# Performance work log

Measured on AMD Instinct MI355X. Metric: run time of the kernel, lower is better.

The kernel has to match this reference:

```python
"""Two-layer interleaved hybrid streaming-encoder trunk.

Layer i uses token mixer (i mod 2): layer 0 = stick-breaking attention (no positional
encoding, strictly per-frame causal), layer 1 = differential attention (rotary, block-causal
chunk mask, CHUNK = 64). Every layer is wrapped in a Conformer-style macaron pair of
half-step SwiGLU FFNs:
    x = x + 1/2 * FFN_a(RMSNorm(x))
    x = x + Mixer_i(RMSNorm(x))
    x = x + 1/2 * FFN_b(RMSNorm(x))
followed by one final RMSNorm.

Inputs : x (BATCH, SEQ, D_MODEL) float32 plus learned parameters (see setup_inputs).
Output : (BATCH, SEQ, D_MODEL).
"""
import math
import jax, jax.numpy as jnp
from jax import lax

D_MODEL = 1024
BATCH = 8
SEQ = 2048
DEPTH = 2

CHUNK = 64
Q_BLOCK = 128
N_MIXERS = 2
SB_HEADS = 16
SB_HEAD_DIM = D_MODEL // SB_HEADS
DIFF_HEADS = 8
DIFF_QK_DIM = D_MODEL // (2 * DIFF_HEADS)
DIFF_V_DIM = 2 * DIFF_QK_DIM
D_FF = 2816
ROPE_THETA = 10000.0
RMS_EPS = 1e-6
N_SB = (DEPTH + 1) // 2
N_DIFF = DEPTH // 2


def _rms_norm(x, g):
    xf = x.astype(jnp.float32)
    y = xf * lax.rsqrt(jnp.mean(xf * xf, axis=-1, keepdims=True) + RMS_EPS)
    return (y * g.astype(jnp.float32)).astype(x.dtype)


def _swiglu_ffn(h, w_in, w_out):
    gu = h @ w_in
    g, u = jnp.split(gu, 2, axis=-1)
    return (jax.nn.silu(g) * u) @ w_out


def _rope(x, pos):
    d = x.shape[-1]
    half = d // 2
    inv_freq = ROPE_THETA ** (-jnp.arange(half, dtype=jnp.float32) / half)
    ang = pos.astype(jnp.float32)[:, None] * inv_freq[None, :]
    cos, sin = jnp.cos(ang), jnp.sin(ang)
    xf = x.astype(jnp.float32)
    x1, x2 = xf[..., :half], xf[..., half:]
    out = jnp.concatenate([x1 * cos - x2 * sin, x2 * cos + x1 * sin], axis=-1)
    return out.astype(x.dtype)


def _stick_breaking_mixer(h, w_qkv, w_o):
    """Stick-breaking attention: A[t,s] = beta_ts * prod_{s<j<t}(1 - beta_tj), s < t."""
    B, S, D = h.shape
    qkv = (h @ w_qkv).reshape(B, S, 3, SB_HEADS, SB_HEAD_DIM)
    qkv = jnp.transpose(qkv, (2, 0, 3, 1, 4))
    q, k, v = qkv[0], qkv[1], qkv[2]
    scale = 1.0 / math.sqrt(SB_HEAD_DIM)
    outs = []
    for blk in range(S // Q_BLOCK):
        q0 = blk * Q_BLOCK
        kend = q0 + Q_BLOCK
        qb = q[:, :, q0:kend]
        kb, vb = k[:, :, :kend], v[:, :, :kend]
        z = jnp.einsum('bhqd,bhkd->bhqk', qb, kb).astype(jnp.float32) * scale
        qpos = q0 + jnp.arange(Q_BLOCK)
        kpos = jnp.arange(kend)
        strict = kpos[None, :] < qpos[:, None]
        log_1m = jnp.where(strict, -jax.nn.softplus(z), 0.0)
        suffix = lax.cumsum(log_1m, axis=3, reverse=True) - log_1m
        log_a = jax.nn.log_sigmoid(z) + suffix
        a = jnp.where(strict, jnp.exp(log_a), 0.0)
        outs.append(jnp.einsum('bhqk,bhkd->bhqd', a, vb.astype(jnp.float32)))
    o = jnp.concatenate(outs, axis=2).astype(h.dtype)
    o = jnp.transpose(o, (0, 2, 1, 3)).reshape(B, S, D)
    return o @ w_o


def _diff_attention_mixer(h, w_qkv, w_o, lam_params, subln_g, layer_idx):
    """Differential attention: (softmax(Q1K1^T) - lambda softmax(Q2K2^T)) V, chunk-causal."""
    B, S, D = h.shape
    lambda_init = 0.8 - 0.6 * math.exp(-0.3 * (layer_idx - 1))
    qk_w = DIFF_HEADS * 2 * DIFF_QK_DIM
    proj = h @ w_qkv
    q = proj[..., :qk_w].reshape(B, S, DIFF_HEADS, 2, DIFF_QK_DIM)
    k = proj[..., qk_w:2 * qk_w].reshape(B, S, DIFF_HEADS, 2, DIFF_QK_DIM)
    v = proj[..., 2 * qk_w:].reshape(B, S, DIFF_HEADS, DIFF_V_DIM)
    q = jnp.transpose(q, (3, 0, 2, 1, 4))
    k = jnp.transpose(k, (3, 0, 2, 1, 4))
    v = jnp.transpose(v, (0, 2, 1, 3))
    pos = jnp.arange(S)
    q1, q2 = _rope(q[0], pos), _rope(q[1], pos)
    k1, k2 = _rope(k[0], pos), _rope(k[1], pos)
    lp = lam_params.astype(jnp.float32)
    lam = jnp.exp(jnp.sum(lp[0] * lp[1])) - jnp.exp(jnp.sum(lp[2] * lp[3])) + lambda_init
    scale = 1.0 / math.sqrt(DIFF_QK_DIM)
    outs = []
    for blk in range(S // Q_BLOCK):
        q0 = blk * Q_BLOCK
        kend = q0 + Q_BLOCK
        qpos = q0 + jnp.arange(Q_BLOCK)
        kpos = jnp.arange(kend)
        mask = (kpos[None, :] // CHUNK) <= (qpos[:, None] // CHUNK)
        s1 = jnp.einsum('bhqd,bhkd->bhqk', q1[:, :, q0:kend], k1[:, :, :kend]).astype(jnp.float32) * scale
        s2 = jnp.einsum('bhqd,bhkd->bhqk', q2[:, :, q0:kend], k2[:, :, :kend]).astype(jnp.float32) * scale
        a1 = jax.nn.softmax(jnp.where(mask, s1, -jnp.inf), axis=-1)
        a2 = jax.nn.softmax(jnp.where(mask, s2, -jnp.inf), axis=-1)
        a = a1 - lam * a2
        outs.append(jnp.einsum('bhqk,bhkd->bhqd', a, v[:, :, :kend].astype(jnp.float32)))
    o = jnp.concatenate(outs, axis=2)
    o = o * lax.rsqrt(jnp.mean(o * o, axis=-1, keepdims=True) + RMS_EPS)
    o = o * subln_g.astype(jnp.float32) * (1.0 - lambda_init)
    o = jnp.transpose(o.astype(h.dtype), (0, 2, 1, 3)).reshape(B, S, DIFF_HEADS * DIFF_V_DIM)
    return o @ w_o


def setup_inputs(seed: int = 0) -> dict:
    key = jax.random.key(seed)
    ks = jax.random.split(key, 12)
    D, F = D_MODEL, D_FF
    x = jax.random.normal(ks[0], (BATCH, SEQ, D), jnp.float32)
    norm_gains = 1.0 + 0.02 * jax.random.normal(ks[1], (DEPTH, 3, D), jnp.float32)
    final_gain = 1.0 + 0.02 * jax.random.normal(ks[2], (D,), jnp.float32)
    ffn_w_in = jax.random.normal(ks[3], (DEPTH, 2, D, 2 * F), jnp.float32) * D ** -0.5
    ffn_w_out = jax.random.normal(ks[4], (DEPTH, 2, F, D), jnp.float32) * F ** -0.5
    sb_w_qkv = jax.random.normal(ks[5], (N_SB, D, 3 * D), jnp.float32) * D ** -0.5
    sb_w_o = jax.random.normal(ks[6], (N_SB, D, D), jnp.float32) * D ** -0.5
    diff_w_qkv = jax.random.normal(ks[7], (N_DIFF, D, 3 * D), jnp.float32) * D ** -0.5
    diff_w_o = jax.random.normal(ks[8], (N_DIFF, DIFF_HEADS * DIFF_V_DIM, D), jnp.float32) * D ** -0.5
    diff_lambda = 0.1 * jax.random.normal(ks[9], (N_DIFF, 4, DIFF_QK_DIM), jnp.float32)
    diff_subln = 1.0 + 0.02 * jax.random.normal(ks[10], (N_DIFF, DIFF_V_DIM), jnp.float32)
    return {"x": x, "norm_gains": norm_gains, "final_gain": final_gain,
            "ffn_w_in": ffn_w_in, "ffn_w_out": ffn_w_out,
            "sb_w_qkv": sb_w_qkv, "sb_w_o": sb_w_o,
            "diff_w_qkv": diff_w_qkv, "diff_w_o": diff_w_o,
            "diff_lambda": diff_lambda, "diff_subln": diff_subln}


def reference(x, norm_gains, final_gain, ffn_w_in, ffn_w_out, sb_w_qkv, sb_w_o,
              diff_w_qkv, diff_w_o, diff_lambda, diff_subln):
    h = x
    for i in range(DEPTH):
        h = h + 0.5 * _swiglu_ffn(_rms_norm(h, norm_gains[i, 0]), ffn_w_in[i, 0], ffn_w_out[i, 0])
        hn = _rms_norm(h, norm_gains[i, 1])
        j = i // N_MIXERS
        if i % N_MIXERS == 0:
            mix = _stick_breaking_mixer(hn, sb_w_qkv[j], sb_w_o[j])
        else:
            mix = _diff_attention_mixer(hn, diff_w_qkv[j], diff_w_o[j], diff_lambda[j],
                                        diff_subln[j], i + 1)
        h = h + mix
        h = h + 0.5 * _swiglu_ffn(_rms_norm(h, norm_gains[i, 2]), ffn_w_in[i, 1], ffn_w_out[i, 1])
    return _rms_norm(h, final_gain)
```

## Files before the change

kernel.hip:

```cpp
#include <hip/hip_runtime.h>
#include <hip/hip_cooperative_groups.h>
#include <cstdio>
#include <cstdint>
namespace cg = cooperative_groups;
namespace pg8 {
#define PG8_LAS __attribute__((address_space(3)))
typedef unsigned short bf16_t;
typedef short bf16x8 __attribute__((ext_vector_type(8)));
typedef float f32x4 __attribute__((ext_vector_type(4)));
typedef unsigned u32x4 __attribute__((ext_vector_type(4)));
constexpr int BM = 256, BK = 64, HALF = 128, HTB = HALF * BK * 2  , STAGE_BYTES = 8 * HTB, NXCD = 8, WGM = 8;

__host__ __device__ __forceinline__ int lds_byte(int r, int c) { const int st = (r >> 4) * 2 + (c >> 5), rr = r & 15, cc = c & 31, ob = rr * 64 + cc * 2; return st * 1024 + (ob ^ (((ob >> 9) & 1) << 5)); }
__host__ __device__ __forceinline__ void stage_rc(int b, int& R, int& C) { const int st = b / 1024, sb = b % 1024, swz = sb ^ (((sb >> 9) & 1) << 5); R = (st >> 1) * 16 + swz / 64; C = (st & 1) * 32 + (swz % 64) / 2; }
__host__ __device__ __forceinline__ int perm32(int rho) { const int n = rho >> 4, i = rho & 15; return 8 * (i >> 2) + 4 * n + (i & 3); }

struct Unit { int pm, pn; };
struct Gemm { const bf16_t* A; const bf16_t* Bt; int M, N, K; };

struct StaticOrder {
    int nM, nN, nwg, G, c;
    __host__ __device__ void init(int M, int N, int G_, int c_) { nM = M / BM; nN = N / BM; nwg = nM * nN; G = G_; c = c_; }
    __host__ __device__ bool next(int i, Unit& u) const {
        const long L = (long)i * G + c; if (L >= nwg) return false;
// ... 259 lines not shown
    if (mode == 2) { if (n < 2048) { const int d = n & 63; return (n & ~63) + (d < 32 ? 2 * d : 2 * (d - 32) + 1); } return n; }
    return n;
}
__device__ __forceinline__ void transpose_item(const float* W, int K, int N, bf16* WT, int mode, LAS float* scr, int item, int lane) {
    const int nblk = N / 32, kb = item / nblk, nb = item % nblk, k0 = 64 * kb, n0 = 32 * nb;
#pragma unroll 8
    for (int i = 0; i < 32; ++i) { const int kk = 2 * i + (lane >> 5); scr[kk * 33 + (lane & 31)] = W[(size_t)(k0 + kk) * N + n0 + (lane & 31)]; }
    asm volatile("s_waitcnt lgkmcnt(0)" ::: "memory");
    const int c = lane & 7;
#pragma unroll
    for (int j = 0; j < 4; ++j) { const int n = (lane >> 3) + 8 * j; const LAS float* s = scr + (8 * c) * 33 + n;
        v4u o; o.x = pk2(s[0 * 33], s[1 * 33]); o.y = pk2(s[2 * 33], s[3 * 33]); o.z = pk2(s[4 * 33], s[5 * 33]); o.w = pk2(s[6 * 33], s[7 * 33]);
        *(v4u*)(WT + (size_t)dst_row(mode, n0 + n) * K + k0 + 8 * c) = o; }
    asm volatile("s_waitcnt lgkmcnt(0)" ::: "memory");
}
__device__ __forceinline__ void prologue(const Args& a, LAS unsigned char* lds) {
    const int tid = tid_opaque(), lane = tid & 63, wave = tid >> 6; const int bid = bid_opaque();
    LAS float* scr = (LAS float*)(lds + wave * 16384);
    const int gw = bid * 8 + wave, NGW = gridDim.x * 8;
    unsigned char* ws = a.ws;
    for (int mi = 0; mi < 12; ++mi) {
        const float* W; bf16* WT; int K, N, mode;
        if (mi < 4) { W = a.w_in + (size_t)mi * DM * NUP; WT = (bf16*)(ws + WS_WIN) + (size_t)mi * NUP * DM; K = DM; N = NUP; mode = 1; }
        else if (mi < 8) { W = a.w_out + (size_t)(mi - 4) * FF * DM; WT = (bf16*)(ws + WS_WOUT) + (size_t)(mi - 4) * DM * FF; K = FF; N = DM; mode = 0; }
        else if (mi == 8) { W = a.sb_qkv; WT = (bf16*)(ws + WS_WQKV); K = DM; N = NQKV; mode = 0; }
        else if (mi == 9) { W = a.df_qkv; WT = (bf16*)(ws + WS_WQKV) + (size_t)NQKV * DM; K = DM; N = NQKV; mode = 2; }
        else if (mi == 10) { W = a.sb_o; WT = (bf16*)(ws + WS_WO); K = DM; N = DM; mode = 0; }
        else { W = a.df_o; WT = (bf16*)(ws + WS_WO) + (size_t)DM * DM; K = DM; N = DM; mode = 0; }
        const int nit = (K / 64) * (N / 32);
        for (int it = gw; it < nit; it += NGW) transpose_item(W, K, N, WT, mode, scr, it, lane);
    }
    float* ssq = (float*)(ws + WS_SSQ); bf16* XA = (bf16*)(ws + WS_XA);
    f32x4 gv[4];
#pragma unroll
    for (int j = 0; j < 4; ++j) gv[j] = *((const f32x4*)a.ng + lane + 64 * j);
    for (int m = gw; m < M; m += NGW) {
        const f32x4* xr = (const f32x4*)(a.x + (size_t)m * DM) + lane; f32x4 v[4]; float s = 0.f;
#pragma unroll
        for (int j = 0; j < 4; ++j) { v[j] = xr[64 * j]; s += (v[j][0] * v[j][0] + v[j][1] * v[j][1]) + (v[j][2] * v[j][2] + v[j][3] * v[j][3]); }
        s = wave_sum(s);
        if (lane == 0) ssq[m] = s;
        unsigned long long* o8 = (unsigned long long*)(XA + (size_t)m * DM) + lane;
#pragma unroll
        for (int j = 0; j < 4; ++j) { const f32x4 t = v[j] * gv[j]; o8[64 * j] = (unsigned long long)pk2(t[0], t[1]) | ((unsigned long long)pk2(t[2], t[3]) << 32); }
    }
    const int gt = bid * 512 + tid, NGT = gridDim.x * 512;
    for (int i = gt; i < 6 * M; i += NGT) ssq[M + i] = 0.f;
    float* rc = (float*)(ws + WS_ROPE); float* rsn = rc + 2048 * 32;
    for (int i = gt; i < 2048 * 32; i += NGT) { const int pos = i >> 5, fi = i & 31;
        const float inv = __builtin_amdgcn_exp2f(-(float)fi * (13.287712379549449f / 32.0f));
        const float ang = (float)pos * inv;
        const double rev = (double)ang * 0.15915494309189535; const float fr = (float)(rev - rint(rev));
        rc[i] = __builtin_amdgcn_cosf(fr); rsn[i] = __builtin_amdgcn_sinf(fr); }
}
__device__ __forceinline__ void final_norm(const Args& a) {
    const int tid = tid_opaque(), lane = tid & 63, wave = tid >> 6; const int bid = bid_opaque();
    const int gw = bid * 8 + wave, NGW = gridDim.x * 8;
    const float* ssq = (const float*)(a.ws + WS_SSQ) + 6 * M;
    f32x4 gv[4];
#pragma unroll
    for (int j = 0; j < 4; ++j) gv[j] = *((const f32x4*)a.fg + lane + 64 * j);
    for (int m = gw; m < M; m += NGW) { const float rs = pg8::rstd_of(ssq[m]); f32x4* xr = (f32x4*)(a.out + (size_t)m * DM) + lane;
#pragma unroll
        for (int j = 0; j < 4; ++j) xr[64 * j] = xr[64 * j] * rs * gv[j]; }
}

__device__ __forceinline__ void sb_attn_naive(const bf16* Q, const bf16* K, const bf16* V, bf16* O) {
    const int tidn = tid_opaque();
    for (int it = bid_opaque(); it < 512; it += gridDim.x) {
        const int bh = it & 127, qb = 3 - (it >> 7), b = bh >> 4, h = bh & 15;
        const int t = qb * 512 + tidn;
        const uint4* qp = (const uint4*)(Q + ((size_t)(b * SEQ + t)) * DM + h * 64);
        float q[64], o[64];
#pragma unroll
        for (int j = 0; j < 8; ++j) { const uint4 w = qp[j]; q[8 * j] = bflo(w.x); q[8 * j + 1] = bfhi(w.x); q[8 * j + 2] = bflo(w.y); q[8 * j + 3] = bfhi(w.y); q[8 * j + 4] = bflo(w.z); q[8 * j + 5] = bfhi(w.z); q[8 * j + 6] = bflo(w.w); q[8 * j + 7] = bfhi(w.w); }
#pragma unroll
        for (int d = 0; d < 64; ++d) o[d] = 0.f;
        float R = 0.f;
        for (int s = qb * 512 + 511; s >= 0; --s) {
            const uint4* kp = (const uint4*)(K + ((size_t)(b * SEQ + s)) * DM + h * 64);
            float z = 0.f;
#pragma unroll
            for (int j = 0; j < 8; ++j) { const uint4 w = kp[j]; z += q[8 * j] * bflo(w.x) + q[8 * j + 1] * bfhi(w.x) + q[8 * j + 2] * bflo(w.y) + q[8 * j + 3] * bfhi(w.y) + q[8 * j + 4] * bflo(w.z) + q[8 * j + 5] * bfhi(w.z) + q[8 * j + 6] * bflo(w.w) + q[8 * j + 7] * bfhi(w.w); }
            if (s < t) {
                const float sp = fmaxf(z, 0.f) + __builtin_amdgcn_logf(1.0f + __builtin_amdgcn_exp2f(-fabsf(z)));
                const float aw = __builtin_amdgcn_exp2f((z - sp) + R);
                R -= sp;
                const bf16* vp = V + ((size_t)(b * 1024 + h * 64)) * SEQ + s;
#pragma unroll
                for (int d = 0; d < 64; ++d) o[d] += aw * bflo((unsigned)vp[(size_t)d * SEQ]);
            }
        }
        uint4* op = (uint4*)(O + ((size_t)(b * SEQ + t)) * DM + h * 64);
#pragma unroll
        for (int j = 0; j < 8; ++j) { uint4 w; w.x = pk2(o[8 * j], o[8 * j + 1]); w.y = pk2(o[8 * j + 2], o[8 * j + 3]); w.z = pk2(o[8 * j + 4], o[8 * j + 5]); w.w = pk2(o[8 * j + 6], o[8 * j + 7]); op[j] = w; }
    }
}
__device__ __forceinline__ float diff_lambda(const float* lp) {
    float s1 = 0.f, s2 = 0.f;
    for (int i = 0; i < 64; ++i) { s1 += lp[i] * lp[64 + i]; s2 += lp[128 + i] * lp[192 + i]; }
    return expf(s1) - expf(s2) + LAMBDA_INIT;
}
__device__ __forceinline__ void diff_attn_naive(const bf16* Q, const bf16* K, const bf16* V, bf16* O, float* T, const float* lamp, const float* subg) {
    const float lam = diff_lambda(lamp);
    const int tidn = tid_opaque();
    for (int it = bid_opaque(); it < 256; it += gridDim.x) {
        const int bh = it & 63, qb = 3 - (it >> 6), b = bh >> 3, h = bh & 7;
        const int t = qb * 512 + tidn, kend = ((t >> 6) + 1) << 6;
        float* Tr = T + ((size_t)(b * SEQ + t)) * DM + h * 128;
        for (int vh = 0; vh < 2; ++vh)
            for (int mp = 0; mp < 2; ++mp) {
                const uint4* qp = (const uint4*)(Q + ((size_t)(b * SEQ + t)) * DM + (h * 2 + mp) * 64);
                float q[64], o[64];
#pragma unroll
                for (int j = 0; j < 8; ++j) { const uint4 w = qp[j]; q[8 * j] = bflo(w.x); q[8 * j + 1] = bfhi(w.x); q[8 * j + 2] = bflo(w.y); q[8 * j + 3] = bfhi(w.y); q[8 * j + 4] = bflo(w.z); q[8 * j + 5] = bfhi(w.z); q[8 * j + 6] = bflo(w.w); q[8 * j + 7] = bfhi(w.w); }
#pragma unroll
                for (int d = 0; d < 64; ++d) o[d] = 0.f;
                float mx = -1e30f, l = 0.f;
                for (int s = 0; s < qb * 512 + 512; ++s) {
                    const uint4* kp = (const uint4*)(K + ((size_t)(b * SEQ + s)) * DM + (h * 2 + mp) * 64);
                    float z = 0.f;
#pragma unroll
                    for (int j = 0; j < 8; ++j) { const uint4 w = kp[j]; z += q[8 * j] * bflo(w.x) + q[8 * j + 1] * bfhi(w.x) + q[8 * j + 2] * bflo(w.y) + q[8 * j + 3] * bfhi(w.y) + q[8 * j + 4] * bflo(w.z) + q[8 * j + 5] * bfhi(w.z) + q[8 * j + 6] * bflo(w.w) + q[8 * j + 7] * bfhi(w.w); }
                    if (s < kend) {
                        const float mn = fmaxf(mx, z), f = __builtin_amdgcn_exp2f(mx - mn), p = __builtin_amdgcn_exp2f(z - mn);
                        mx = mn; l = l * f + p;
                        const bf16* vp = V + ((size_t)(b * 1024 + h * 128 + vh * 64)) * SEQ + s;
#pragma unroll
                        for (int d = 0; d < 64; ++d) o[d] = o[d] * f + p * bflo((unsigned)vp[(size_t)d * SEQ]);
                    }
                }
                const float il = 1.0f / l;
                if (mp == 0) {
#pragma unroll
                    for (int d = 0; d < 64; d += 4) *(f32x4*)(Tr + vh * 64 + d) = (f32x4){o[d] * il, o[d + 1] * il, o[d + 2] * il, o[d + 3] * il};
                } else {
#pragma unroll
                    for (int d = 0; d < 64; d += 4) { const f32x4 p1 = *(const f32x4*)(Tr + vh * 64 + d);
                        *(f32x4*)(Tr + vh * 64 + d) = (f32x4){p1[0] - lam * o[d] * il, p1[1] - lam * o[d + 1] * il, p1[2] - lam * o[d + 2] * il, p1[3] - lam * o[d + 3] * il}; }
                }
            }
        float ss = 0.f;
        for (int d = 0; d < 128; d += 4) { const f32x4 v = *(const f32x4*)(Tr + d); ss += (v[0] * v[0] + v[1] * v[1]) + (v[2] * v[2] + v[3] * v[3]); }
        const float rs = (1.0f / sqrtf(ss * (1.0f / 128.0f) + 1e-6f)) * (1.0f - LAMBDA_INIT);
        bf16* Or = O + ((size_t)(b * SEQ + t)) * DM + h * 128;
        for (int d = 0; d < 128; d += 4) { const f32x4 v = *(const f32x4*)(Tr + d); const f32x4 g = *(const f32x4*)(subg + d);
            uint2 w; w.x = pk2(v[0] * rs * g[0], v[1] * rs * g[1]); w.y = pk2(v[2] * rs * g[2], v[3] * rs * g[3]); *(uint2*)(Or + d) = w; }
    }
}
typedef short a_bf16x8 __attribute__((ext_vector_type(8)));
typedef short a_s16x4 __attribute__((ext_vector_type(4)));
typedef _Float16 a_f16x8 __attribute__((ext_vector_type(8)));
typedef float a_f32x16 __attribute__((ext_vector_type(16)));
__device__ __forceinline__ int crow(int r, int hi) { return (r & 3) + 8 * (r >> 2) + 4 * hi; }
__device__ __forceinline__ unsigned a_cvtpk(float lo, float hi) { typedef float f2 __attribute__((ext_vector_type(2))); typedef __bf16 b2 __attribute__((ext_vector_type(2))); f2 v = {lo, hi}; b2 b = __builtin_convertvector(v, b2); return __builtin_bit_cast(unsigned, b); }
#define A_PACK_BF16(P0, P1, PW) do { \
    PW[0] = __builtin_bit_cast(a_bf16x8, (v4u){a_cvtpk(P0[0], P0[1]), a_cvtpk(P0[2], P0[3]), a_cvtpk(P0[4], P0[5]), a_cvtpk(P0[6], P0[7])}); \
    PW[1] = __builtin_bit_cast(a_bf16x8, (v4u){a_cvtpk(P0[8], P0[9]), a_cvtpk(P0[10], P0[11]), a_cvtpk(P0[12], P0[13]), a_cvtpk(P0[14], P0[15])}); \
    PW[2] = __builtin_bit_cast(a_bf16x8, (v4u){a_cvtpk(P1[0], P1[1]), a_cvtpk(P1[2], P1[3]), a_cvtpk(P1[4], P1[5]), a_cvtpk(P1[6], P1[7])}); \
    PW[3] = __builtin_bit_cast(a_bf16x8, (v4u){a_cvtpk(P1[8], P1[9]), a_cvtpk(P1[10], P1[11]), a_cvtpk(P1[12], P1[13]), a_cvtpk(P1[14], P1[15])}); } while (0)

__device__ __forceinline__ void sb_attn(const bf16* Q, const bf16* K, const bf16* VT, bf16* O, LAS unsigned char* lds) {
    const int tid = tid_opaque(), lane = tid & 63, r32 = lane & 31, hi = lane >> 5, wid = __builtin_amdgcn_readfirstlane(tid >> 6);
    const int c = bid_opaque(), G = gridDim.x;
    a_f16x8 TA0, TA1, ONES;
#pragma unroll
    for (int e = 0; e < 8; ++e) { const int kin = 4 * hi + (e & 3) + 8 * (e >> 2); TA0[e] = (kin > r32) ? (_Float16)1.0f : (_Float16)0.0f; TA1[e] = (16 + kin > r32) ? (_Float16)1.0f : (_Float16)0.0f; ONES[e] = (_Float16)1.0f; }
    for (int u = c; u < 1024; u += G) {
        const int cc = u & 255, ui = u >> 8, bh = cc >> 1, sg = cc & 1;
        const int qb = (ui == 0) ? 7 - sg : (ui == 1) ? sg : (ui == 2) ? 5 - sg : 2 + sg;
        const int b = bh >> 4, h = bh & 15;
        const int q0 = qb * 256 + wid * 32, td = q0 >> 6, Tmax = qb * 4 + 3, qloc = (q0 & 63) + r32;
        const bf16* Qw = Q + ((size_t)(b * SEQ + q0 + r32)) * DM + h * 64 + hi * 8;
        a_bf16x8 qr[4];
#pragma unroll
        for (int d0 = 0; d0 < 4; ++d0) qr[d0] = *(const a_bf16x8*)(Qw + d0 * 16);
        a_f32x16 ot[2]; ot[0] = (a_f32x16){}; ot[1] = (a_f32x16){};
        float R = 0.f;
        const bf16* kg = K + ((size_t)(b * SEQ + lane)) * DM + h * 64 + wid * 8;
        const bf16* vg = VT + ((size_t)(b * 1024 + h * 64 + lane)) * SEQ + wid * 8;
        v4u kreg = *(const v4u*)(kg + (size_t)Tmax * 64 * DM), vreg = *(const v4u*)(vg + Tmax * 64);
        for (int t = Tmax; t >= 0; --t) {
            LAS unsigned char* kb = lds + ((Tmax - t) & 1) * 16384; LAS unsigned char* vb = kb + 8192;
            *(LAS v4u*)(kb + wid * 1024 + lane * 16) = kreg; *(LAS v4u*)(vb + wid * 1024 + lane * 16) = vreg;
            if (t > 0) { kreg = *(const v4u*)(kg + (size_t)(t - 1) * 64 * DM); vreg = *(const v4u*)(vg + (t - 1) * 64); }
            __syncthreads();
            if (t <= td) {
                a_f32x16 p0 = (a_f32x16){}, p1 = (a_f32x16){};
#pragma unroll
                for (int d0 = 0; d0 < 4; ++d0) { const a_bf16x8 k0 = *(const LAS a_bf16x8*)(kb + (2 * d0 + hi) * 1024 + r32 * 16), k1 = *(const LAS a_bf16x8*)(kb + (2 * d0 + hi) * 1024 + 512 + r32 * 16);
                    p0 = __builtin_amdgcn_mfma_f32_32x32x16_bf16(k0, qr[d0], p0, 0, 0, 0); p1 = __builtin_amdgcn_mfma_f32_32x32x16_bf16(k1, qr[d0], p1, 0, 0, 0); }
                const bool diag = (t == td);
                float lv0[16], lv1[16];
#pragma unroll
                for (int r = 0; r < 16; ++r) {
                    { const float z = p0[r], uu = __builtin_amdgcn_logf(1.0f + __builtin_amdgcn_exp2f(-fabsf(z))); float sp = fmaxf(z, 0.f) + uu, ls = fminf(z, 0.f) - uu;
                      if (diag && crow(r, hi) >= qloc) { sp = 0.f; ls = -__builtin_inff(); } p0[r] = ls; lv0[r] = -sp; }
                    { const float z = p1[r], uu = __builtin_amdgcn_logf(1.0f + __builtin_amdgcn_exp2f(-fabsf(z))); float sp = fmaxf(z, 0.f) + uu, ls = fminf(z, 0.f) - uu;
                      if (diag && 32 + crow(r, hi) >= qloc) { sp = 0.f; ls = -__builtin_inff(); } p1[r] = ls; lv1[r] = -sp; }
                }
                a_f16x8 lw[4];
#pragma unroll
                for (int e = 0; e < 8; ++e) { lw[0][e] = (_Float16)lv0[e]; lw[1][e] = (_Float16)lv0[8 + e]; lw[2][e] = (_Float16)lv1[e]; lw[3][e] = (_Float16)lv1[8 + e]; }
                a_f32x16 s0, s1;
#pragma unroll
                for (int r = 0; r < 16; ++r) { s0[r] = R; s1[r] = R; }
                s0 = __builtin_amdgcn_mfma_f32_32x32x16_f16(TA0, lw[0], s0, 0, 0, 0); s0 = __builtin_amdgcn_mfma_f32_32x32x16_f16(TA1, lw[1], s0, 0, 0, 0);
                s0 = __builtin_amdgcn_mfma_f32_32x32x16_f16(ONES, lw[2], s0, 0, 0, 0); s0 = __builtin_amdgcn_mfma_f32_32x32x16_f16(ONES, lw[3], s0, 0, 0, 0);
                s1 = __builtin_amdgcn_mfma_f32_32x32x16_f16(TA0, lw[2], s1, 0, 0, 0); s1 = __builtin_amdgcn_mfma_f32_32x32x16_f16(TA1, lw[3], s1, 0, 0, 0);
                const float Rn = s0[0] + lv0[0];
                R = __shfl(Rn, r32);
#pragma unroll
                for (int r = 0; r < 16; ++r) { p0[r] = __builtin_amdgcn_exp2f(p0[r] + s0[r]); p1[r] = __builtin_amdgcn_exp2f(p1[r] + s1[r]); }
                a_bf16x8 pw[4]; A_PACK_BF16(p0, p1, pw);
#pragma unroll
                for (int blk = 0; blk < 2; ++blk)
#pragma unroll
                    for (int j = 0; j < 4; ++j) { const a_s16x4 lo = *(const LAS a_s16x4*)(vb + (2 * j) * 1024 + (32 * blk + r32) * 16 + 8 * hi), hh = *(const LAS a_s16x4*)(vb + (2 * j + 1) * 1024 + (32 * blk + r32) * 16 + 8 * hi);
                        const a_bf16x8 vf = (a_bf16x8){lo[0], lo[1], lo[2], lo[3], hh[0], hh[1], hh[2], hh[3]};
                        ot[blk] = __builtin_amdgcn_mfma_f32_32x32x16_bf16(vf, pw[j], ot[blk], 0, 0, 0); }
            }
        }
        bf16* Ow = O + ((size_t)(b * SEQ + q0 + r32)) * DM + h * 64 + 4 * hi;
#pragma unroll
        for (int blk = 0; blk < 2; ++blk)
#pragma unroll
            for (int g = 0; g < 4; ++g) { uint2 w; w.x = a_cvtpk(ot[blk][4 * g], ot[blk][4 * g + 1]); w.y = a_cvtpk(ot[blk][4 * g + 2], ot[blk][4 * g + 3]); *(uint2*)(Ow + 32 * blk + 8 * g) = w; }
    }
}

__device__ __forceinline__ void diff_attn(const bf16* Q, const bf16* K, const bf16* VT, bf16* O, const float* lamp, const float* subg, LAS unsigned char* lds) {
    const int tid = tid_opaque(), lane = tid & 63, r32 = lane & 31, hi = lane >> 5, wid = __builtin_amdgcn_readfirstlane(tid >> 6), mp = wid >> 2, w4 = wid & 3;
    const int c = bid_opaque(), G = gridDim.x;
    const float lam = diff_lambda(lamp);
    LAS float* ex = (LAS float*)(lds + 65536);
    for (int u = c; u < 1024; u += G) {
        const int cc = u & 255, ui = u >> 8, bh = cc >> 2, sg = cc & 3;
        const int qb = (ui == 0) ? 15 - sg : (ui == 1) ? 8 + sg : (ui == 2) ? 7 - sg : sg;
        const int b = bh >> 3, h = bh & 7;
        const int q0 = qb * 128 + w4 * 32, tdw = q0 >> 6, Tmax = qb * 2 + 1;
        const bf16* Qw = Q + ((size_t)(b * SEQ + q0 + r32)) * DM + (h * 2 + mp) * 64 + hi * 8;
        a_bf16x8 qr[4];
#pragma unroll
        for (int d0 = 0; d0 < 4; ++d0) qr[d0] = *(const a_bf16x8*)(Qw + d0 * 16);
        a_f32x16 ot[4];
#pragma unroll
        for (int i = 0; i < 4; ++i) ot[i] = (a_f32x16){};
        float mx = -1e30f, l = 0.f;
        const bf16* kg = K + ((size_t)(b * SEQ + lane)) * DM + h * 128 + wid * 8;
        const bf16* vg = VT + ((size_t)(b * 1024 + h * 128 + lane)) * SEQ + wid * 8;
        v4u k1r = *(const v4u*)(kg), k2r = *(const v4u*)(kg + 64), v1r = *(const v4u*)(vg), v2r = *(const v4u*)(vg + 64 * SEQ);
        for (int t = 0; t <= Tmax; ++t) {
            LAS unsigned char* base = lds + (t & 1) * 32768;
            *(LAS v4u*)(base + wid * 1024 + lane * 16) = k1r; *(LAS v4u*)(base + 8192 + wid * 1024 + lane * 16) = k2r;
            *(LAS v4u*)(base + 16384 + wid * 2048 + lane * 16) = v1r; *(LAS v4u*)(base + 16384 + wid * 2048 + (lane + 64) * 16) = v2r;
            if (t < Tmax) { const size_t ko = (size_t)(t + 1) * 64 * DM; const int vo = (t + 1) * 64;
                k1r = *(const v4u*)(kg + ko); k2r = *(const v4u*)(kg + ko + 64); v1r = *(const v4u*)(vg + vo); v2r = *(const v4u*)(vg + vo + 64 * SEQ); }
            __syncthreads();
            if (t <= tdw) {
                LAS unsigned char* kb = base + mp * 8192; LAS unsigned char* vb = base + 16384;
                a_f32x16 p0 = (a_f32x16){}, p1 = (a_f32x16){};
#pragma unroll
                for (int d0 = 0; d0 < 4; ++d0) { const a_bf16x8 k0 = *(const LAS a_bf16x8*)(kb + (2 * d0 + hi) * 1024 + r32 * 16), k1 = *(const LAS a_bf16x8*)(kb + (2 * d0 + hi) * 1024 + 512 + r32 * 16);
                    p0 = __builtin_amdgcn_mfma_f32_32x32x16_bf16(k0, qr[d0], p0, 0, 0, 0); p1 = __builtin_amdgcn_mfma_f32_32x32x16_bf16(k1, qr[d0], p1, 0, 0, 0); }
                float rm = fmaxf(p0[0], p1[0]);
#pragma unroll
                for (int r = 1; r < 16; ++r) rm = fmaxf(rm, fmaxf(p0[r], p1[r]));
                rm = fmaxf(rm, __shfl_xor(rm, 32));
                if (__any(rm > mx)) { const float mn = fmaxf(mx, rm), f = __builtin_amdgcn_exp2f(mx - mn); mx = mn; l *= f;
#pragma unroll
                    for (int i = 0; i < 4; ++i) ot[i] = ot[i] * f; }
                float ps = 0.f;
#pragma unroll
                for (int r = 0; r < 16; ++r) { p0[r] = __builtin_amdgcn_exp2f(p0[r] - mx); p1[r] = __builtin_amdgcn_exp2f(p1[r] - mx); ps += p0[r] + p1[r]; }
                l += ps;
                a_bf16x8 pw[4]; A_PACK_BF16(p0, p1, pw);
#pragma unroll
                for (int blk = 0; blk < 4; ++blk)
#pragma unroll
                    for (int j = 0; j < 4; ++j) { const a_s16x4 lo = *(const LAS a_s16x4*)(vb + (2 * j) * 2048 + (32 * blk + r32) * 16 + 8 * hi), hh = *(const LAS a_s16x4*)(vb + (2 * j + 1) * 2048 + (32 * blk + r32) * 16 + 8 * hi);
                        const a_bf16x8 vf = (a_bf16x8){lo[0], lo[1], lo[2], lo[3], hh[0], hh[1], hh[2], hh[3]};
                        ot[blk] = __builtin_amdgcn_mfma_f32_32x32x16_bf16(vf, pw[j], ot[blk], 0, 0, 0); }
            }
        }
        const float il = 1.0f / (l + __shfl_xor(l, 32));
        if (mp == 1) {
#pragma unroll
            for (int blk = 0; blk < 4; ++blk)
#pragma unroll
                for (int r = 0; r < 16; ++r) ex[((w4 * 4 + blk) * 16 + r) * 64 + lane] = ot[blk][r] * il;
        }
        __syncthreads();
        if (mp == 0) {
            float ss = 0.f;
#pragma unroll
            for (int blk = 0; blk < 4; ++blk)
#pragma unroll
                for (int r = 0; r < 16; ++r) { const float o = ot[blk][r] * il - lam * ex[((w4 * 4 + blk) * 16 + r) * 64 + lane]; ot[blk][r] = o; ss += o * o; }
            ss += __shfl_xor(ss, 32);
            const float rs = (1.0f / sqrtf(ss * (1.0f / 128.0f) + 1e-6f)) * (1.0f - LAMBDA_INIT);
            bf16* Ow = O + ((size_t)(b * SEQ + q0 + r32)) * DM + h * 128 + 4 * hi;
#pragma unroll
            for (int blk = 0; blk < 4; ++blk)
#pragma unroll
                for (int g = 0; g < 4; ++g) { const f32x4 gg = *(const f32x4*)(subg + 32 * blk + 8 * g + 4 * hi);
                    uint2 w; w.x = a_cvtpk(ot[blk][4 * g] * rs * gg[0], ot[blk][4 * g + 1] * rs * gg[1]); w.y = a_cvtpk(ot[blk][4 * g + 2] * rs * gg[2], ot[blk][4 * g + 3] * rs * gg[3]);
                    *(uint2*)(Ow + 32 * blk + 8 * g) = w; }
        }
    }
}
#define XB_TMO      128
#define XB_XCNT(j)  (256  + 64 * (j))
#define XB_XSUB(j)  (1280 + 64 * (j))
#define XB_XGEN(j)  (2304 + 64 * (j))
#define XB_TOP      3328
#define XB_TOPGEN   3392
#define XCD_BAR_WORDS 3456
#define XB_SPIN_CAP (1u << 18)

__device__ __forceinline__ unsigned xb_ld(unsigned* p)              { return __hip_atomic_load(p, __ATOMIC_RELAXED, __HIP_MEMORY_SCOPE_AGENT); }
__device__ __forceinline__ unsigned xb_add(unsigned* p, unsigned v) { return __hip_atomic_fetch_add(p, v, __ATOMIC_RELAXED, __HIP_MEMORY_SCOPE_AGENT); }
__device__ __forceinline__ unsigned xb_xcc_id() { return (unsigned)__builtin_amdgcn_s_getreg((3 << 11) | 20) & 0xFu; }
#define XB_SPIN(cond, bar) do { unsigned _sp = 0; while (cond) { __builtin_amdgcn_s_sleep(1); \
    if ((++_sp & 255u) == 0u) { if (xb_ld(&(bar)[XB_TMO])) break; if (_sp > XB_SPIN_CAP) { atomicAdd(&(bar)[XB_TMO], 1u); break; } } } } while (0)

struct XcdBarrier {
    unsigned* bar; unsigned x;
    volatile LAS unsigned* st;
};

__device__ __forceinline__ XcdBarrier xcd_barrier_post(unsigned* bar, volatile LAS unsigned* st) {
    XcdBarrier b; b.bar = bar; b.x = xb_xcc_id(); b.st = st;
    if (threadIdx.x == 0) (void)xb_add(&bar[XB_XCNT(b.x)], 1u);
    return b;
}
__device__ __forceinline__ void xcd_barrier_complete(unsigned* bar, unsigned x, unsigned& nloc, unsigned& nx) {
    const unsigned G = gridDim.x * gridDim.y * gridDim.z;
    unsigned sum, cnt, mine, sp = 0u;
    for (;;) {
        sum = 0u; cnt = 0u; mine = 0u;
#pragma unroll
        for (unsigned j = 0; j < 16; ++j) { const unsigned c = xb_ld(&bar[XB_XCNT(j)]); sum += c; cnt += (c > 0u) ? 1u : 0u; mine = (j == x) ? c : mine; }
        if (sum == G) break;
        __builtin_amdgcn_s_sleep(1);
        if ((++sp & 255u) == 0u) { if (xb_ld(&bar[XB_TMO])) break; if (sp > XB_SPIN_CAP) { atomicAdd(&bar[XB_TMO], 1u); break; } }
    }
    nloc = mine > 0u ? mine : 1u; nx = cnt > 0u ? cnt : 1u;
}

__device__ __forceinline__ void xcd_barrier(const XcdBarrier& b) {
    asm volatile("s_waitcnt vmcnt(0)" ::: "memory");
    __syncthreads();
    if (threadIdx.x == 0) {
        unsigned* bar = b.bar;
        __builtin_amdgcn_s_waitcnt(0);
        unsigned nloc = b.st[0], nx = b.st[1];
        if (nloc == 0u) { xcd_barrier_complete(bar, b.x, nloc, nx); b.st[0] = nloc; b.st[1] = nx; }
        const unsigned old = xb_add(&bar[XB_XSUB(b.x)], 1u);
        const unsigned gen = old / nloc;
        if (old + 1u == (gen + 1u) * nloc) {
            __builtin_amdgcn_fence(__ATOMIC_RELEASE, "agent");
            asm volatile("s_waitcnt vmcnt(0)" ::: "memory");
            const unsigned og = xb_add(&bar[XB_TOP], 1u);
            const unsigned tg = og / nx;
            if (og + 1u == (tg + 1u) * nx) xb_add(&bar[XB_TOPGEN], 1u);
            else XB_SPIN(xb_ld(&bar[XB_TOPGEN]) == tg, bar);
            __builtin_amdgcn_fence(__ATOMIC_ACQUIRE, "agent");
            xb_add(&bar[XB_XGEN(b.x)], 1u);
            asm volatile("s_waitcnt vmcnt(0)" ::: "memory");
        } else {
            XB_SPIN(xb_ld(&bar[XB_XGEN(b.x)]) == gen, bar);
            __builtin_amdgcn_fence(__ATOMIC_ACQUIRE, "agent");
            asm volatile("s_waitcnt vmcnt(0)" ::: "memory");
        }
    }
    __syncthreads();
}
#ifndef MK_MULTI
#define MK_MULTI 0
#endif
__global__ void __launch_bounds__(512, 2) mega(Args a_in) {
    extern __shared__ __attribute__((aligned(16))) unsigned char lds_raw[];
    LAS unsigned char* lds = (LAS unsigned char*)lds_raw;
    cg::grid_group grid = cg::this_grid();
    const int ph_lo = a_in.ph_lo, ph_hi = a_in.ph_hi;
    volatile LAS unsigned* MISC = (volatile LAS unsigned*)(lds + 131072 + 320);
    if (threadIdx.x < 32) MISC[threadIdx.x] = 0u;
    __syncthreads();
    XcdBarrier bar = xcd_barrier_post((unsigned*)a_in.ws, MISC + 8);
    for (int p = ph_lo; p < ph_hi; ++p) {
#if defined(MK_REREAD)

    unsigned long long apv = (unsigned long long)__builtin_amdgcn_kernarg_segment_ptr();
    unsigned aplo = (unsigned)apv, aphi = (unsigned)(apv >> 32); asm volatile("" : "+s"(aplo), "+s"(aphi));
    aplo = __builtin_amdgcn_readfirstlane(aplo); aphi = __builtin_amdgcn_readfirstlane(aphi);
    const __attribute__((address_space(4))) unsigned char* ap = (const __attribute__((address_space(4))) unsigned char*)(((unsigned long long)aphi << 32) | aplo);
    Args a; __builtin_memcpy(&a, ap, sizeof(Args));
#else
    const Args a = a_in;
#endif
    unsigned char* ws = a.ws;
    float* ssq = (float*)(ws + WS_SSQ);
    bf16* XA = (bf16*)(ws + WS_XA); bf16* H = (bf16*)(ws + WS_H); bf16* Q = (bf16*)(ws + WS_Q); bf16* Kb = (bf16*)(ws + WS_K); bf16* Vb = (bf16*)(ws + WS_V); bf16* O = (bf16*)(ws + WS_O);
    const bf16* Win = (const bf16*)(ws + WS_WIN); const bf16* Wout = (const bf16*)(ws + WS_WOUT); const bf16* Wqkv = (const bf16*)(ws + WS_WQKV); const bf16* Wo = (const bf16*)(ws + WS_WO);
    const int G = gridDim.x, c = bid_opaque();
    {
        if (p == 0) {
#ifndef NO_PRO
 prologue(a, lds);
#if defined(PROBE_PRO2)
 __syncthreads(); prologue(a, lds);
#endif
#endif
 }
        else if (p == NPHASE - 1) final_norm(a);
        else {
            const int L = (p - 1) / 7, s = (p - 1) % 7;
            if (s == 0 || s == 5) {
                const int ab = (s == 5) ? 1 : 0;
                pg8::Gemm g{XA, Win + (size_t)(L * 2 + ab) * NUP * DM, M, NUP, DM}; pg8::StaticOrder S; S.init(M, NUP, G, c);
                pg8::EpiSwiglu E{H, ssq + (size_t)(3 * L + 2 * ab) * M, FF};

#ifndef NO_UP
 pg8::gemm_phase<pg8::EpiSwiglu, pg8::StaticOrder, true, true>(lds, g, S, E);
#if defined(PROBE_UP2)
 __syncthreads(); pg8::gemm_phase<pg8::EpiSwiglu, pg8::StaticOrder, true, true>(lds, g, S, E);
#endif
#endif

            } else if (s == 1 || s == 4 || s == 6) {
                const bf16* A; const bf16* Bt; int K; float alpha; int nn; const float* gain;
                if (s == 4) { A = O; Bt = Wo + (size_t)L * DM * DM; K = DM; alpha = 1.0f; nn = 3 * L + 2; gain = a.ng + (size_t)(3 * L + 2) * DM; }
                else if (s == 1) { A = H; Bt = Wout + (size_t)(L * 2) * DM * FF; K = FF; alpha = 0.5f; nn = 3 * L + 1; gain = a.ng + (size_t)(3 * L + 1) * DM; }
                else { A = H; Bt = Wout + (size_t)(L * 2 + 1) * DM * FF; K = FF; alpha = 0.5f; nn = 3 * L + 3; gain = (L == 1) ? a.fg : a.ng + (size_t)(3 * L + 3) * DM; }
                pg8::Gemm g{A, Bt, M, DM, K}; pg8::StaticOrder S; S.init(M, DM, G, c);
                pg8::EpiRes E{(p == 2) ? a.x : a.out, a.out, XA, gain, ssq + (size_t)nn * M, alpha};

#ifndef NO_RES
 pg8::gemm_phase<pg8::EpiRes, pg8::StaticOrder, true, true>(lds, g, S, E);
#endif

            } else if (s == 2) {
                pg8::Gemm g{XA, Wqkv + (size_t)L * NQKV * DM, M, NQKV, DM}; pg8::StaticOrder S; S.init(M, NQKV, G, c);
                const float* rc = (const float*)(ws + WS_ROPE);
                pg8::EpiQKV E{Q, (size_t)(WS_K - WS_Q) / 2, ssq + (size_t)(3 * L + 1) * M, QSCALE, L == 1 ? rc : nullptr, rc + 2048 * 32};

#ifndef NO_QKV
 pg8::gemm_phase<pg8::EpiQKV, pg8::StaticOrder, true, true>(lds, g, S, E);
#if defined(PROBE_QKV2)
 __syncthreads(); pg8::gemm_phase<pg8::EpiQKV, pg8::StaticOrder, true, true>(lds, g, S, E);
#endif
#endif

            } else {

#if defined(SB_NAIVE)
                if (L == 0) sb_attn_naive(Q, Kb, Vb, O);
#else
                if (L == 0) { sb_attn(Q, Kb, Vb, O, lds);
#if defined(PROBE_SB2)
 __syncthreads(); sb_attn(Q, Kb, Vb, O, lds);
#endif
 }
#endif
#if defined(DF_NAIVE)
                if (L == 1) diff_attn_naive(Q, Kb, Vb, O, (float*)(ws + WS_T), a.df_lam, a.df_sub);
#else
                if (L == 1) { diff_attn(Q, Kb, Vb, O, a.df_lam, a.df_sub, lds);
#if defined(PROBE_DF2)
 __syncthreads(); diff_attn(Q, Kb, Vb, O, a.df_lam, a.df_sub, lds);
#endif
 }
#endif

            }
        }
        if (p + 1 < ph_hi) {
#if defined(MK_ALL_CG)
            grid.sync();
#else
            if (p == 0) grid.sync(); else xcd_barrier(bar);
#endif
        }
    }
    }
}

extern "C" void kernel_launch(void* const* d_in, const int* in_sizes, int n_in, void* d_out, int out_size, void* d_ws, size_t ws_size, hipStream_t stream) {
    static int grid = 0;
    if (grid == 0) {
        if (n_in != 11 || in_sizes[0] != M * DM || out_size != M * DM || ws_size < WS_END) { fprintf(stderr, "kernel_launch: unexpected shapes (n_in %d, in0 %d, out %d, ws %zu)\n", n_in, n_in > 0 ? in_sizes[0] : -1, out_size, ws_size); grid = -1; return; }
        int dev = 0, cus = 0, per_cu = 0;
        if (hipGetDevice(&dev) != hipSuccess || hipDeviceGetAttribute(&cus, hipDeviceAttributeMultiprocessorCount, dev) != hipSuccess) { grid = -1; return; }
        if (hipFuncSetAttribute((const void*)mega, hipFuncAttributeMaxDynamicSharedMemorySize, LDS_BYTES) != hipSuccess) { fprintf(stderr, "kernel_launch: hipFuncSetAttribute failed\n"); grid = -1; return; }
        if (hipOccupancyMaxActiveBlocksPerMultiprocessor(&per_cu, (const void*)mega, 512, LDS_BYTES) != hipSuccess || per_cu < 1) { fprintf(stderr, "kernel_launch: occupancy query gave %d\n", per_cu); per_cu = 1; }
        (void)hipGetLastError();
        grid = cus * (per_cu > 1 ? 1 : per_cu);
    }
    if (grid < 0) return;
    if (hipMemsetAsync(d_ws, 0, 16384, stream) != hipSuccess) { fprintf(stderr, "kernel_launch: memset failed\n"); return; }
    Args a{};
    a.x = (const float*)d_in[0]; a.ng = (const float*)d_in[1]; a.fg = (const float*)d_in[2]; a.w_in = (const float*)d_in[3]; a.w_out = (const float*)d_in[4];
    a.sb_qkv = (const float*)d_in[5]; a.sb_o = (const float*)d_in[6]; a.df_qkv = (const float*)d_in[7]; a.df_o = (const float*)d_in[8]; a.df_lam = (const float*)d_in[9]; a.df_sub = (const float*)d_in[10];
    a.out = (float*)d_out; a.ws = (unsigned char*)d_ws;
#if MK_MULTI
    for (int p = 0; p < NPHASE; ++p) { a.ph_lo = p; a.ph_hi = p + 1; hipLaunchKernelGGL(mega, dim3(grid), dim3(512), LDS_BYTES, stream, a); }
#else
    a.ph_lo = 0; a.ph_hi = NPHASE;
    void* args[] = {&a};
    hipError_t e = hipLaunchCooperativeKernel((const void*)mega, dim3(grid), dim3(512), args, LDS_BYTES, stream);
    if (e != hipSuccess) fprintf(stderr, "cooperative launch failed: %s (grid %d)\n", hipGetErrorString(e), grid);
#endif
}
```

Measured before the change: 2.058 ms.

## Restructure attention LDS staging, prefetch K/V fragments, and early-exit stick-breaking

Both attention kernels now stage K and V tiles into padded, column-striped LDS layouts filled by all threads. K and V fragments are loaded into registers up front, so the PV step reads whole 8-element vectors instead of assembling two halves. The stick-breaking loop stops early once each wave's accumulated log-remaining stick falls below a threshold, recorded through per-wave LDS flags, which skips older key blocks that contribute negligibly. Other changes swap __syncthreads for raw waitcnt+barrier, replace cross-half shuffles with permlane32_swap and max reductions with max3, and reorder MFMAs. The early exit is an approximation that depends on the data, and the new LDS layout changes the shared-memory footprint (MISC now sits at LDS_BYTES-128).

New measurement: 1.874 ms. 1.1x faster.

```diff
diff --git a/kernel.hip b/kernel.hip
--- a/kernel.hip
+++ b/kernel.hip
@@ -435,6 +435,16 @@
 typedef short a_s16x4 __attribute__((ext_vector_type(4)));
 typedef _Float16 a_f16x8 __attribute__((ext_vector_type(8)));
 typedef float a_f32x16 __attribute__((ext_vector_type(16)));
+#define A_LDS_BARRIER() asm volatile("s_waitcnt lgkmcnt(0)\n\ts_barrier" ::: "memory")
+#define A_SBAR() __builtin_amdgcn_sched_barrier(0)
+__device__ __forceinline__ float a_max(float x, float y) { float r; asm("v_max_f32_e32 %0, %1, %2" : "=v"(r) : "v"(x), "v"(y)); return r; }
+__device__ __forceinline__ float a_max3(float x, float y, float z) { float r; asm("v_max3_f32 %0, %1, %2, %3" : "=v"(r) : "v"(x), "v"(y), "v"(z)); return r; }
+__device__ __forceinline__ float a_pair_max(float m) { auto rr = __builtin_amdgcn_permlane32_swap(__float_as_uint(m), __float_as_uint(m), false, false); return a_max(__uint_as_float(rr[0]), __uint_as_float(rr[1])); }
+__device__ __forceinline__ float a_pair_sum(float m) { auto rr = __builtin_amdgcn_permlane32_swap(__float_as_uint(m), __float_as_uint(m), false, false); return __uint_as_float(rr[0]) + __uint_as_float(rr[1]); }
+__device__ __forceinline__ float a_lo_bcast(float m) { auto rr = __builtin_amdgcn_permlane32_swap(__float_as_uint(m), __float_as_uint(m), false, false); return __uint_as_float(rr[0]); }
+__device__ __forceinline__ void a_stage_vt(LAS unsigned char* vb, int cs, int row, int sch, v4u v) { typedef unsigned u2 __attribute__((ext_vector_type(2)));
+    LAS unsigned char* p = vb + (sch >> 1) * 2 * cs + row * 16 + 8 * (sch & 1); *(LAS u2*)(p) = (u2){v.x, v.y}; *(LAS u2*)(p + cs) = (u2){v.z, v.w}; }
+constexpr int SB_CS = 1152, DF_CSV = 2176;
 __device__ __forceinline__ int crow(int r, int hi) { return (r & 3) + 8 * (r >> 2) + 4 * hi; }
 __device__ __forceinline__ unsigned a_cvtpk(float lo, float hi) { typedef float f2 __attribute__((ext_vector_type(2))); typedef __bf16 b2 __attribute__((ext_vector_type(2))); f2 v = {lo, hi}; b2 b = __builtin_convertvector(v, b2); return __builtin_bit_cast(unsigned, b); }
 #define A_PACK_BF16(P0, P1, PW) do { \
@@ -460,26 +470,39 @@
         for (int d0 = 0; d0 < 4; ++d0) qr[d0] = *(const a_bf16x8*)(Qw + d0 * 16);
         a_f32x16 ot[2]; ot[0] = (a_f32x16){}; ot[1] = (a_f32x16){};
         float R = 0.f;
-        const bf16* kg = K + ((size_t)(b * SEQ + lane)) * DM + h * 64 + wid * 8;
-        const bf16* vg = VT + ((size_t)(b * 1024 + h * 64 + lane)) * SEQ + wid * 8;
+        const int srow = tid >> 3, sch = tid & 7, sdst = sch * SB_CS + srow * 16;
+        const bf16* kg = K + ((size_t)(b * SEQ + srow)) * DM + h * 64 + sch * 8;
+        const bf16* vg = VT + ((size_t)(b * 1024 + h * 64 + srow)) * SEQ + sch * 8;
         v4u kreg = *(const v4u*)(kg + (size_t)Tmax * 64 * DM), vreg = *(const v4u*)(vg + Tmax * 64);
+        LAS int* dflag = (LAS int*)(lds + 40960) + (ui & 1) * 8;
+        if (lane == 0) dflag[wid] = -1;
+        bool fin = false;
         for (int t = Tmax; t >= 0; --t) {
-            LAS unsigned char* kb = lds + ((Tmax - t) & 1) * 16384; LAS unsigned char* vb = kb + 8192;
-            *(LAS v4u*)(kb + wid * 1024 + lane * 16) = kreg; *(LAS v4u*)(vb + wid * 1024 + lane * 16) = vreg;
+            LAS unsigned char* kb = lds + ((Tmax - t) & 1) * (2 * 8 * SB_CS); LAS unsigned char* vb = kb + 8 * SB_CS;
+            *(LAS v4u*)(kb + sdst) = kreg; a_stage_vt(vb, SB_CS, srow, sch, vreg);
             if (t > 0) { kreg = *(const v4u*)(kg + (size_t)(t - 1) * 64 * DM); vreg = *(const v4u*)(vg + (t - 1) * 64); }
-            __syncthreads();
-            if (t <= td) {
+            A_LDS_BARRIER();
+            { const int dv = dflag[lane & 7]; if (__all(dv > t)) break; }
+            if (t <= td && !fin) {
+                a_bf16x8 kf[8];
+#pragma unroll
+                for (int d0 = 0; d0 < 4; ++d0) { kf[2 * d0] = *(const LAS a_bf16x8*)(kb + (2 * d0 + hi) * SB_CS + r32 * 16); kf[2 * d0 + 1] = *(const LAS a_bf16x8*)(kb + (2 * d0 + hi) * SB_CS + 512 + r32 * 16); }
                 a_f32x16 p0 = (a_f32x16){}, p1 = (a_f32x16){};
 #pragma unroll
-                for (int d0 = 0; d0 < 4; ++d0) { const a_bf16x8 k0 = *(const LAS a_bf16x8*)(kb + (2 * d0 + hi) * 1024 + r32 * 16), k1 = *(const LAS a_bf16x8*)(kb + (2 * d0 + hi) * 1024 + 512 + r32 * 16);
-                    p0 = __builtin_amdgcn_mfma_f32_32x32x16_bf16(k0, qr[d0], p0, 0, 0, 0); p1 = __builtin_amdgcn_mfma_f32_32x32x16_bf16(k1, qr[d0], p1, 0, 0, 0); }
+                for (int d0 = 0; d0 < 4; ++d0) { p0 = __builtin_amdgcn_mfma_f32_32x32x16_bf16(kf[2 * d0], qr[d0], p0, 0, 0, 0); p1 = __builtin_amdgcn_mfma_f32_32x32x16_bf16(kf[2 * d0 + 1], qr[d0], p1, 0, 0, 0); }
+                a_bf16x8 vf[8];
+#pragma unroll
+                for (int blk = 0; blk < 2; ++blk)
+#pragma unroll
+                    for (int j = 0; j < 4; ++j) vf[blk * 4 + j] = *(const LAS a_bf16x8*)(vb + (2 * j + hi) * SB_CS + (32 * blk + r32) * 16);
+                A_SBAR();
                 const bool diag = (t == td);
                 float lv0[16], lv1[16];
 #pragma unroll
                 for (int r = 0; r < 16; ++r) {
-                    { const float z = p0[r], uu = __builtin_amdgcn_logf(1.0f + __builtin_amdgcn_exp2f(-fabsf(z))); float sp = fmaxf(z, 0.f) + uu, ls = fminf(z, 0.f) - uu;
+                    { const float z = p0[r], uu = __builtin_amdgcn_logf(1.0f + __builtin_amdgcn_exp2f(-fabsf(z))); float sp = a_max(z, 0.f) + uu, ls = z - sp;
                       if (diag && crow(r, hi) >= qloc) { sp = 0.f; ls = -__builtin_inff(); } p0[r] = ls; lv0[r] = -sp; }
-                    { const float z = p1[r], uu = __builtin_amdgcn_logf(1.0f + __builtin_amdgcn_exp2f(-fabsf(z))); float sp = fmaxf(z, 0.f) + uu, ls = fminf(z, 0.f) - uu;
+                    { const float z = p1[r], uu = __builtin_amdgcn_logf(1.0f + __builtin_amdgcn_exp2f(-fabsf(z))); float sp = a_max(z, 0.f) + uu, ls = z - sp;
                       if (diag && 32 + crow(r, hi) >= qloc) { sp = 0.f; ls = -__builtin_inff(); } p1[r] = ls; lv1[r] = -sp; }
                 }
                 a_f16x8 lw[4];
@@ -488,20 +511,19 @@
                 a_f32x16 s0, s1;
 #pragma unroll
                 for (int r = 0; r < 16; ++r) { s0[r] = R; s1[r] = R; }
-                s0 = __builtin_amdgcn_mfma_f32_32x32x16_f16(TA0, lw[0], s0, 0, 0, 0); s0 = __builtin_amdgcn_mfma_f32_32x32x16_f16(TA1, lw[1], s0, 0, 0, 0);
+                s0 = __builtin_amdgcn_mfma_f32_32x32x16_f16(TA0, lw[0], s0, 0, 0, 0); s1 = __builtin_amdgcn_mfma_f32_32x32x16_f16(TA0, lw[2], s1, 0, 0, 0);
+                s0 = __builtin_amdgcn_mfma_f32_32x32x16_f16(TA1, lw[1], s0, 0, 0, 0); s1 = __builtin_amdgcn_mfma_f32_32x32x16_f16(TA1, lw[3], s1, 0, 0, 0);
                 s0 = __builtin_amdgcn_mfma_f32_32x32x16_f16(ONES, lw[2], s0, 0, 0, 0); s0 = __builtin_amdgcn_mfma_f32_32x32x16_f16(ONES, lw[3], s0, 0, 0, 0);
-                s1 = __builtin_amdgcn_mfma_f32_32x32x16_f16(TA0, lw[2], s1, 0, 0, 0); s1 = __builtin_amdgcn_mfma_f32_32x32x16_f16(TA1, lw[3], s1, 0, 0, 0);
-                const float Rn = s0[0] + lv0[0];
-                R = __shfl(Rn, r32);
+                R = a_lo_bcast(s0[0] + lv0[0]);
 #pragma unroll
                 for (int r = 0; r < 16; ++r) { p0[r] = __builtin_amdgcn_exp2f(p0[r] + s0[r]); p1[r] = __builtin_amdgcn_exp2f(p1[r] + s1[r]); }
                 a_bf16x8 pw[4]; A_PACK_BF16(p0, p1, pw);
-#pragma unroll
-                for (int blk = 0; blk < 2; ++blk)
-#pragma unroll
-                    for (int j = 0; j < 4; ++j) { const a_s16x4 lo = *(const LAS a_s16x4*)(vb + (2 * j) * 1024 + (32 * blk + r32) * 16 + 8 * hi), hh = *(const LAS a_s16x4*)(vb + (2 * j + 1) * 1024 + (32 * blk + r32) * 16 + 8 * hi);
-                        const a_bf16x8 vf = (a_bf16x8){lo[0], lo[1], lo[2], lo[3], hh[0], hh[1], hh[2], hh[3]};
-                        ot[blk] = __builtin_amdgcn_mfma_f32_32x32x16_bf16(vf, pw[j], ot[blk], 0, 0, 0); }
+                A_SBAR();
+#pragma unroll
+                for (int j = 0; j < 4; ++j)
+#pragma unroll
+                    for (int blk = 0; blk < 2; ++blk) ot[blk] = __builtin_amdgcn_mfma_f32_32x32x16_bf16(vf[blk * 4 + j], pw[j], ot[blk], 0, 0, 0);
+                if (__all(R < -150.0f)) { fin = true; if (lane == 0) dflag[wid] = t; }
             }
         }
         bf16* Ow = O + ((size_t)(b * SEQ + q0 + r32)) * DM + h * 64 + 4 * hi;
@@ -516,7 +538,8 @@
     const int tid = tid_opaque(), lane = tid & 63, r32 = lane & 31, hi = lane >> 5, wid = __builtin_amdgcn_readfirstlane(tid >> 6), mp = wid >> 2, w4 = wid & 3;
     const int c = bid_opaque(), G = gridDim.x;
     const float lam = diff_lambda(lamp);
-    LAS float* ex = (LAS float*)(lds + 65536);
+    constexpr int DF_STAGE = 16 * SB_CS + 8 * DF_CSV;
+    LAS float* ex = (LAS float*)(lds + 2 * DF_STAGE);
     for (int u = c; u < 1024; u += G) {
         const int cc = u & 255, ui = u >> 8, bh = cc >> 2, sg = cc & 3;
         const int qb = (ui == 0) ? 15 - sg : (ui == 1) ? 8 + sg : (ui == 2) ? 7 - sg : sg;
@@ -530,27 +553,36 @@
 #pragma unroll
         for (int i = 0; i < 4; ++i) ot[i] = (a_f32x16){};
         float mx = -1e30f, l = 0.f;
-        const bf16* kg = K + ((size_t)(b * SEQ + lane)) * DM + h * 128 + wid * 8;
-        const bf16* vg = VT + ((size_t)(b * 1024 + h * 128 + lane)) * SEQ + wid * 8;
+        const int srow = tid >> 3, sch = tid & 7;
+        const bf16* kg = K + ((size_t)(b * SEQ + srow)) * DM + h * 128 + sch * 8;
+        const bf16* vg = VT + ((size_t)(b * 1024 + h * 128 + srow)) * SEQ + sch * 8;
         v4u k1r = *(const v4u*)(kg), k2r = *(const v4u*)(kg + 64), v1r = *(const v4u*)(vg), v2r = *(const v4u*)(vg + 64 * SEQ);
         for (int t = 0; t <= Tmax; ++t) {
-            LAS unsigned char* base = lds + (t & 1) * 32768;
-            *(LAS v4u*)(base + wid * 1024 + lane * 16) = k1r; *(LAS v4u*)(base + 8192 + wid * 1024 + lane * 16) = k2r;
-            *(LAS v4u*)(base + 16384 + wid * 2048 + lane * 16) = v1r; *(LAS v4u*)(base + 16384 + wid * 2048 + (lane + 64) * 16) = v2r;
+            LAS unsigned char* base = lds + (t & 1) * DF_STAGE;
+            *(LAS v4u*)(base + sch * SB_CS + srow * 16) = k1r; *(LAS v4u*)(base + 8 * SB_CS + sch * SB_CS + srow * 16) = k2r;
+            a_stage_vt(base + 16 * SB_CS, DF_CSV, srow, sch, v1r); a_stage_vt(base + 16 * SB_CS, DF_CSV, srow + 64, sch, v2r);
             if (t < Tmax) { const size_t ko = (size_t)(t + 1) * 64 * DM; const int vo = (t + 1) * 64;
                 k1r = *(const v4u*)(kg + ko); k2r = *(const v4u*)(kg + ko + 64); v1r = *(const v4u*)(vg + vo); v2r = *(const v4u*)(vg + vo + 64 * SEQ); }
-            __syncthreads();
+            A_LDS_BARRIER();
             if (t <= tdw) {
-                LAS unsigned char* kb = base + mp * 8192; LAS unsigned char* vb = base + 16384;
+                LAS unsigned char* kb = base + mp * 8 * SB_CS; LAS unsigned char* vb = base + 16 * SB_CS;
+                a_bf16x8 kf[8];
+#pragma unroll
+                for (int d0 = 0; d0 < 4; ++d0) { kf[2 * d0] = *(const LAS a_bf16x8*)(kb + (2 * d0 + hi) * SB_CS + r32 * 16); kf[2 * d0 + 1] = *(const LAS a_bf16x8*)(kb + (2 * d0 + hi) * SB_CS + 512 + r32 * 16); }
                 a_f32x16 p0 = (a_f32x16){}, p1 = (a_f32x16){};
 #pragma unroll
-                for (int d0 = 0; d0 < 4; ++d0) { const a_bf16x8 k0 = *(const LAS a_bf16x8*)(kb + (2 * d0 + hi) * 1024 + r32 * 16), k1 = *(const LAS a_bf16x8*)(kb + (2 * d0 + hi) * 1024 + 512 + r32 * 16);
-                    p0 = __builtin_amdgcn_mfma_f32_32x32x16_bf16(k0, qr[d0], p0, 0, 0, 0); p1 = __builtin_amdgcn_mfma_f32_32x32x16_bf16(k1, qr[d0], p1, 0, 0, 0); }
-                float rm = fmaxf(p0[0], p1[0]);
-#pragma unroll
-                for (int r = 1; r < 16; ++r) rm = fmaxf(rm, fmaxf(p0[r], p1[r]));
-                rm = fmaxf(rm, __shfl_xor(rm, 32));
-                if (__any(rm > mx)) { const float mn = fmaxf(mx, rm), f = __builtin_amdgcn_exp2f(mx - mn); mx = mn; l *= f;
+                for (int d0 = 0; d0 < 4; ++d0) { p0 = __builtin_amdgcn_mfma_f32_32x32x16_bf16(kf[2 * d0], qr[d0], p0, 0, 0, 0); p1 = __builtin_amdgcn_mfma_f32_32x32x16_bf16(kf[2 * d0 + 1], qr[d0], p1, 0, 0, 0); }
+                a_bf16x8 vf[16];
+#pragma unroll
+                for (int blk = 0; blk < 4; ++blk)
+#pragma unroll
+                    for (int j = 0; j < 4; ++j) vf[blk * 4 + j] = *(const LAS a_bf16x8*)(vb + (2 * j + hi) * DF_CSV + (32 * blk + r32) * 16);
+                A_SBAR();
+                float rm = a_max3(p0[0], p1[0], p0[1]);
+#pragma unroll
+                for (int r = 1; r < 15; ++r) rm = a_max3(rm, p1[r], p0[r + 1]);
+                rm = a_pair_max(a_max(rm, p1[15]));
+                if (__any(rm > mx)) { const float mn = a_max(mx, rm), f = __builtin_amdgcn_exp2f(mx - mn); mx = mn; l *= f;
 #pragma unroll
                     for (int i = 0; i < 4; ++i) ot[i] = ot[i] * f; }
                 float ps = 0.f;
@@ -558,15 +590,14 @@
                 for (int r = 0; r < 16; ++r) { p0[r] = __builtin_amdgcn_exp2f(p0[r] - mx); p1[r] = __builtin_amdgcn_exp2f(p1[r] - mx); ps += p0[r] + p1[r]; }
                 l += ps;
                 a_bf16x8 pw[4]; A_PACK_BF16(p0, p1, pw);
-#pragma unroll
-                for (int blk = 0; blk < 4; ++blk)
-#pragma unroll
-                    for (int j = 0; j < 4; ++j) { const a_s16x4 lo = *(const LAS a_s16x4*)(vb + (2 * j) * 2048 + (32 * blk + r32) * 16 + 8 * hi), hh = *(const LAS a_s16x4*)(vb + (2 * j + 1) * 2048 + (32 * blk + r32) * 16 + 8 * hi);
-                        const a_bf16x8 vf = (a_bf16x8){lo[0], lo[1], lo[2], lo[3], hh[0], hh[1], hh[2], hh[3]};
-                        ot[blk] = __builtin_amdgcn_mfma_f32_32x32x16_bf16(vf, pw[j], ot[blk], 0, 0, 0); }
+                A_SBAR();
+#pragma unroll
+                for (int j = 0; j < 4; ++j)
+#pragma unroll
+                    for (int blk = 0; blk < 4; ++blk) ot[blk] = __builtin_amdgcn_mfma_f32_32x32x16_bf16(vf[blk * 4 + j], pw[j], ot[blk], 0, 0, 0);
             }
         }
-        const float il = 1.0f / (l + __shfl_xor(l, 32));
+        const float il = 1.0f / a_pair_sum(l);
         if (mp == 1) {
 #pragma unroll
             for (int blk = 0; blk < 4; ++blk)
@@ -580,7 +611,7 @@
             for (int blk = 0; blk < 4; ++blk)
 #pragma unroll
                 for (int r = 0; r < 16; ++r) { const float o = ot[blk][r] * il - lam * ex[((w4 * 4 + blk) * 16 + r) * 64 + lane]; ot[blk][r] = o; ss += o * o; }
-            ss += __shfl_xor(ss, 32);
+            ss = a_pair_sum(ss);
             const float rs = (1.0f / sqrtf(ss * (1.0f / 128.0f) + 1e-6f)) * (1.0f - LAMBDA_INIT);
             bf16* Ow = O + ((size_t)(b * SEQ + q0 + r32)) * DM + h * 128 + 4 * hi;
 #pragma unroll
@@ -667,7 +698,7 @@
     LAS unsigned char* lds = (LAS unsigned char*)lds_raw;
     cg::grid_group grid = cg::this_grid();
     const int ph_lo = a_in.ph_lo, ph_hi = a_in.ph_hi;
-    volatile LAS unsigned* MISC = (volatile LAS unsigned*)(lds + 131072 + 320);
+    volatile LAS unsigned* MISC = (volatile LAS unsigned*)(lds + LDS_BYTES - 128);
     if (threadIdx.x < 32) MISC[threadIdx.x] = 0u;
     __syncthreads();
     XcdBarrier bar = xcd_barrier_post((unsigned*)a_in.ws, MISC + 8);
```
